# Optimization experiments

Measured on AMD Instinct MI355X. Metric: run time of the kernel, lower is better.

## Reference

```python
import math
import jax, jax.numpy as jnp
from jax import lax

D_MODEL = 1024
BATCH = 8
SEQ = 2048
DEPTH = 4
DEC_BATCH = 128
DEC_SEQ = 8
PAST_LEN = 16384

N_MIXERS = 3
N_LAYERS_A = (DEPTH + 2) // 3
N_LAYERS_B = (DEPTH + 1) // 3
N_LAYERS_C = DEPTH // 3
D_FF = 4 * D_MODEL
CONV_W = 4
NORM_EPS = 1e-6

D_LRU = D_MODEL
LRU_BLOCKS = 8
LRU_BLOCK = D_LRU // LRU_BLOCKS
LRU_C = 8.0

D_SSM = 2 * D_MODEL
SSM_HEADDIM = 64
SSM_HEADS = D_SSM // SSM_HEADDIM
SSM_GROUPS = 8
SSM_HPG = SSM_HEADS // SSM_GROUPS
SSM_STATE = 128
SSM_CONV_DIM = D_SSM + 2 * SSM_GROUPS * SSM_STATE
SSM_IN = D_SSM + SSM_CONV_DIM + SSM_HEADS
SSM_CHUNK = 128
SSM_NORM_EPS = 1e-5

RWKV_HEAD = 64
RWKV_HEADS = D_MODEL // RWKV_HEAD
D_DECAY_LORA = 64
D_AAA_LORA = 64
D_GATE_LORA = 128
GN_EPS = 64e-5


def rmsnorm(x, w):
    xf = x.astype(jnp.float32)
    y = xf * lax.rsqrt(jnp.mean(xf * xf, axis=-1, keepdims=True) + NORM_EPS)
    return (y * w.astype(jnp.float32)).astype(x.dtype)


def causal_conv(x, buf, w, b):
    L = x.shape[1]
    xp = jnp.concatenate([buf.astype(x.dtype), x], axis=1)
    y = b + xp[:, 0:L] * w[0]
    for k in range(1, CONV_W):
        y = y + xp[:, k:k + L] * w[k]
    return y, xp[:, -(CONV_W - 1):]


def _lin_combine(e1, e2):
    a1, b1 = e1
    a2, b2 = e2
    return a1 * a2, a2 * b1 + b2


def rglru_mixer(u, conv_buf, h0, start_pos, w_in, conv_w, conv_b, w_r, b_r, w_i, b_i, lam, w_out):
    bsz, L, _ = u.shape
    f32 = jnp.float32
    xb, gate = jnp.split(u @ w_in, 2, axis=-1)
    xc, new_buf = causal_conv(xb, conv_buf, conv_w, conv_b)
    xblk = xc.reshape(bsz, L, LRU_BLOCKS, LRU_BLOCK)
    r = jax.nn.sigmoid(jnp.einsum("blhi,hij->blhj", xblk, w_r).reshape(bsz, L, D_LRU) + b_r)
    i = jax.nn.sigmoid(jnp.einsum("blhi,hij->blhj", xblk, w_i).reshape(bsz, L, D_LRU) + b_i)
    log_a = -LRU_C * r.astype(f32) * jax.nn.softplus(-lam.astype(f32))
    reset = ((start_pos + jnp.arange(L)) == 0)[None, :, None]
    a = jnp.where(reset, 0.0, jnp.exp(log_a))
    mult = jnp.where(reset, 1.0, jnp.sqrt(-jnp.expm1(2.0 * log_a)))
    bterm = mult * (i * xc).astype(f32)
    bterm = bterm.at[:, 0].add(a[:, 0] * h0.astype(f32))
    _, h = lax.associative_scan(_lin_combine, (a, bterm), axis=1)
    y = (h * jax.nn.gelu(gate.astype(f32))).astype(u.dtype)
    return y @ w_out, new_buf, h[:, -1].astype(h0.dtype)


def ssd_chunked(x, dt, A, B, C, s0):
    f32 = jnp.float32
    bsz, L = x.shape[:2]
    q = SSM_CHUNK if L % SSM_CHUNK == 0 else L
    nc = L // q
    xc = x.reshape(bsz, nc, q, SSM_GROUPS, SSM_HPG, SSM_HEADDIM).astype(f32)
    dtc = dt.reshape(bsz, nc, q, SSM_GROUPS, SSM_HPG).astype(f32)
    Bc = B.reshape(bsz, nc, q, SSM_GROUPS, SSM_STATE).astype(f32)
    Cc = C.reshape(bsz, nc, q, SSM_GROUPS, SSM_STATE).astype(f32)
    acs = jnp.cumsum(dtc * A, axis=2)
    xdt = xc * dtc[..., None]
    seg = acs[:, :, :, None] - acs[:, :, None, :]
    mask = jnp.tril(jnp.ones((q, q), bool))[:, :, None, None]
    Ldec = jnp.exp(jnp.where(mask, seg, -jnp.inf))
    CB = jnp.einsum("bcign,bcjgn->bcijg", Cc, Bc)
    y_diag = jnp.einsum("bcijg,bcijge,bcjgep->bcigep", CB, Ldec, xdt)
    decay_end = jnp.exp(acs[:, :, -1:] - acs)
    st = jnp.einsum("bcjgn,bcjge,bcjgep->bcgepn", Bc, decay_end, xdt)
    chunk_decay = jnp.exp(acs[:, :, -1])

    def step(s, inp):
        dec, st_c = inp
        return s * dec[..., None, None] + st_c, s

    s_fin, s_start = lax.scan(step, s0.astype(f32),
                              (jnp.moveaxis(chunk_decay, 1, 0), jnp.moveaxis(st, 1, 0)))
    s_start = jnp.moveaxis(s_start, 0, 1)
    y_off = jnp.einsum("bcign,bcige,bcgepn->bcigep", Cc, jnp.exp(acs), s_start)
    y = (y_diag + y_off).reshape(bsz, L, SSM_GROUPS, SSM_HPG, SSM_HEADDIM)
    return y, s_fin


def mamba2_mixer(u, conv_buf, ssm0, w_in, conv_w, conv_b, dt_bias, a_log, d_skip, norm_w, w_out):
    bsz, L, _ = u.shape
    f32 = jnp.float32
    z, xbc, dt = jnp.split(u @ w_in, [D_SSM, D_SSM + SSM_CONV_DIM], axis=-1)
    xbc, new_buf = causal_conv(xbc, conv_buf, conv_w, conv_b)
    xbc = jax.nn.silu(xbc)
    xs, Bm, Cm = jnp.split(xbc, [D_SSM, D_SSM + SSM_GROUPS * SSM_STATE], axis=-1)
    xs = xs.reshape(bsz, L, SSM_GROUPS, SSM_HPG, SSM_HEADDIM)
    Bm = Bm.reshape(bsz, L, SSM_GROUPS, SSM_STATE)
    Cm = Cm.reshape(bsz, L, SSM_GROUPS, SSM_STATE)
    dt = jax.nn.softplus(dt.astype(f32) + dt_bias.astype(f32)).reshape(bsz, L, SSM_GROUPS, SSM_HPG)
    A = -jnp.exp(a_log.astype(f32)).reshape(SSM_GROUPS, SSM_HPG)
    s0 = ssm0.reshape(bsz, SSM_GROUPS, SSM_HPG, SSM_HEADDIM, SSM_STATE)
    y, s_fin = ssd_chunked(xs, dt, A, Bm, Cm, s0)
    y = y + d_skip.astype(f32).reshape(SSM_GROUPS, SSM_HPG, 1) * xs.astype(f32)
    yg = (y.reshape(bsz, L, D_SSM) * jax.nn.silu(z.astype(f32))).reshape(bsz, L, SSM_GROUPS, D_SSM // SSM_GROUPS)
    yg = yg * lax.rsqrt(jnp.mean(yg * yg, axis=-1, keepdims=True) + SSM_NORM_EPS)
    yg = (yg.reshape(bsz, L, D_SSM) * norm_w.astype(f32)).astype(u.dtype)
    s_fin = s_fin.reshape(bsz, SSM_HEADS, SSM_HEADDIM, SSM_STATE).astype(ssm0.dtype)
    return yg @ w_out, new_buf, s_fin


def rwkv7_mixer(u, shift0, wkv0, mu, w_rkv, w0, w_w1, w_w2, a0, w_a1, w_a2, w_g1, w_g2,
                k_k, k_a, r_k, lnx_w, lnx_b, w_out):
    bsz, L, _ = u.shape
    f32 = jnp.float32
    prev = jnp.concatenate([shift0[:, None].astype(u.dtype), u[:, :-1]], axis=1)
    xm = u[None] + (prev - u)[None] * mu[:, None, None, :]
    r, k, v = jnp.einsum("sbld,sde->sble", xm[:3], w_rkv)
    xw, xa, xg = xm[3], xm[4], xm[5]
    w_log = -jax.nn.softplus(-(w0 + jnp.tanh(xw @ w_w1) @ w_w2)) - 0.5
    decay = jnp.exp(-jnp.exp(w_log.astype(f32)))
    a = jax.nn.sigmoid(a0 + (xa @ w_a1) @ w_a2)
    g = jax.nn.sigmoid(xg @ w_g1) @ w_g2

    def heads(t):
        return t.reshape(bsz, L, RWKV_HEADS, RWKV_HEAD).astype(f32)

    kk = heads(k * k_k)
    kk = kk / jnp.maximum(jnp.linalg.norm(kk, axis=-1, keepdims=True), 1e-12)
    k = k * (1.0 + (a - 1.0) * k_a)
    r_h, k_h, v_h, a_h, w_h = heads(r), heads(k), heads(v), heads(a), heads(decay)

    def step(S, inp):
        r_t, k_t, v_t, kk_t, a_t, w_t = inp
        sa = jnp.einsum("bhvk,bhk->bhv", S, kk_t)
        S = (S * w_t[:, :, None, :] - sa[..., None] * (kk_t * a_t)[:, :, None, :]
             + v_t[..., None] * k_t[:, :, None, :])
        return S, jnp.einsum("bhvk,bhk->bhv", S, r_t)

    seq = tuple(jnp.moveaxis(t, 1, 0) for t in (r_h, k_h, v_h, kk, a_h, w_h))
    S_fin, o = lax.scan(step, wkv0.astype(f32), seq)
    o = jnp.moveaxis(o, 0, 1)
    mean = jnp.mean(o, axis=-1, keepdims=True)
    var = jnp.mean(jnp.square(o - mean), axis=-1, keepdims=True)
    o = ((o - mean) * lax.rsqrt(var + GN_EPS)).reshape(bsz, L, D_MODEL) * lnx_w + lnx_b
    bonus = (jnp.sum(r_h * k_h * r_k, axis=-1, keepdims=True) * v_h).reshape(bsz, L, D_MODEL)
    out = ((o + bonus) * g).astype(u.dtype)
    return out @ w_out, u[:, -1], S_fin.astype(wkv0.dtype)


def sqrelu_mlp(u, w1, w2):
    return jnp.square(jax.nn.relu(u @ w1)) @ w2


def run_trunk(x, lru_conv, lru_h, ssm_conv, ssm_state, rw_shift, rw_wkv, start_pos, p):
    n_lc, n_lh, n_sc, n_ss, n_rs, n_rw = [], [], [], [], [], []
    ia = ib = ic = 0
    for layer in range(DEPTH):
        u = rmsnorm(x, p["norm_mix"][layer])
        kind = layer % N_MIXERS
        if kind == 0:
            out, cb, h = rglru_mixer(u, lru_conv[ia], lru_h[ia], start_pos,
                                     p["lru_w_in"][ia], p["lru_conv_w"][ia], p["lru_conv_b"][ia],
                                     p["lru_w_r"][ia], p["lru_b_r"][ia], p["lru_w_i"][ia], p["lru_b_i"][ia],
                                     p["lru_lambda"][ia], p["lru_w_out"][ia])
            n_lc.append(cb)
            n_lh.append(h)
            ia += 1
        elif kind == 1:
            out, cb, s = mamba2_mixer(u, ssm_conv[ib], ssm_state[ib],
                                      p["ssm_w_in"][ib], p["ssm_conv_w"][ib], p["ssm_conv_b"][ib],
                                      p["ssm_dt_bias"][ib], p["ssm_a_log"][ib], p["ssm_d"][ib],
                                      p["ssm_norm_w"][ib], p["ssm_w_out"][ib])
            n_sc.append(cb)
            n_ss.append(s)
            ib += 1
        else:
            out, sh, S = rwkv7_mixer(u, rw_shift[ic], rw_wkv[ic],
                                     p["rwkv_mu"][ic], p["rwkv_w_rkv"][ic], p["rwkv_w0"][ic],
                                     p["rwkv_w_w1"][ic], p["rwkv_w_w2"][ic], p["rwkv_a0"][ic],
                                     p["rwkv_w_a1"][ic], p["rwkv_w_a2"][ic], p["rwkv_w_g1"][ic],
                                     p["rwkv_w_g2"][ic], p["rwkv_k_k"][ic], p["rwkv_k_a"][ic],
                                     p["rwkv_r_k"][ic], p["rwkv_lnx_w"][ic], p["rwkv_lnx_b"][ic],
                                     p["rwkv_w_out"][ic])
            n_rs.append(sh)
            n_rw.append(S)
            ic += 1
        x = x + out.astype(x.dtype)
        x = x + sqrelu_mlp(rmsnorm(x, p["norm_ffn"][layer]), p["ffn_w1"][layer], p["ffn_w2"][layer]).astype(x.dtype)
# ... rest of the reference not shown
```

## Files before the change

### kernel.hip

```cpp
#include <hip/hip_runtime.h>
#include <hip/hip_cooperative_groups.h>
#include <stdint.h>
#include <stdio.h>
#include <string.h>
namespace cg = cooperative_groups;

typedef unsigned short bf16_t;
typedef __attribute__((ext_vector_type(8))) short bf16x8;
typedef __attribute__((ext_vector_type(16))) float f32x16;

#define DI __device__ __forceinline__

constexpr int T_ = 17408;
constexpr int TP_ = 16384;
constexpr int NTHR = 256;
constexpr int MT_ = T_ / 128;

enum {
  I_XP = 0, I_XS, I_ST_LC, I_ST_LH, I_ST_SC, I_ST_SS, I_ST_RS, I_ST_RW,
  I_NMIX, I_NFFN, I_NFIN,
  I_LRU_WIN, I_LRU_CW, I_LRU_CB, I_LRU_WR, I_LRU_BR, I_LRU_WI, I_LRU_BI, I_LRU_LAM, I_LRU_WOUT,
  I_SSM_WIN, I_SSM_CW, I_SSM_CB, I_SSM_DTB, I_SSM_ALOG, I_SSM_D, I_SSM_NW, I_SSM_WOUT,
  I_RW_MU, I_RW_WRKV, I_RW_W0, I_RW_WW1, I_RW_WW2, I_RW_A0, I_RW_WA1, I_RW_WA2, I_RW_WG1, I_RW_WG2,
  I_RW_KK, I_RW_KA, I_RW_RK, I_RW_LNW, I_RW_LNB, I_RW_WOUT,
// ... 364 lines not shown
        const float la = -8.f * rg * spl;
        const float xc = bf2f(XC[(size_t)row * 1024 + ch]);
        const bool reset = (row < TP_) && ((row & 2047) == 0);
        const float a = reset ? 0.f : __expf(la);
        const float mult = reset ? 1.f : sqrtf(fmaxf(-expm1f(2.f * la), 0.f));
        AA[(size_t)row * 1024 + ch] = a;
        BBp[(size_t)row * 1024 + ch] = mult * ig * xc;
      }
  } else {
#pragma unroll
    for (int mi = 0; mi < 2; ++mi)
#pragma unroll
      for (int ni = 0; ni < 2; ++ni)
#pragma unroll
        for (int r = 0; r < 16; ++r) {
          const int row = m0 + wm * 64 + mi * 32 + (r & 3) + 8 * (r >> 2) + 4 * hh;
          const int col = n0 + wn * 64 + ni * 32 + r32;
          epi_elem<EPI>(j, row, col, acc[mi][ni][r]);
          if ((r & 7) == 7) __builtin_amdgcn_sched_barrier(0);
        }
  }
}

constexpr int DSLOT = 24576;
template <int EPI>
DI void gemm_tile_dma(const GJob& j, int m0, int n0, int k0, int k1, char* smem, unsigned* wflag = nullptr, unsigned epoch = 0u) {
  const int tid = TIDX, lane = tid & 63, w = tid >> 6;
  const int wm = w >> 1, wn = w & 1, r32 = lane & 31, hh = lane >> 5;
  f32x16 acc[2][4];
#pragma unroll
  for (int a = 0; a < 2; ++a)
#pragma unroll
    for (int b = 0; b < 4; ++b)
#pragma unroll
      for (int r = 0; r < 16; ++r) acc[a][b][r] = 0.f;
  const int nk = k1 - k0;
  const int dr = lane >> 2;
  const int dc = (lane & 3) ^ ((lane >> 4) & 3);
  const int nlim = j.nvalid - 1;
  const size_t kofs = (size_t)k0 * 32 + dc * 8;
  const bf16_t* gA0 = j.A + (size_t)(m0 + 32 * w + dr) * j.lda + kofs;
  const bf16_t* gA1 = j.A + (size_t)(m0 + 32 * w + 16 + dr) * j.lda + kofs;
  const bf16_t* gB0 = j.Bt + (size_t)min(n0 + 64 * w + dr, nlim) * j.ldb + kofs;
  const bf16_t* gB1 = j.Bt + (size_t)min(n0 + 64 * w + 16 + dr, nlim) * j.ldb + kofs;
  const bf16_t* gB2 = j.Bt + (size_t)min(n0 + 64 * w + 32 + dr, nlim) * j.ldb + kofs;
  const bf16_t* gB3 = j.Bt + (size_t)min(n0 + 64 * w + 48 + dr, nlim) * j.ldb + kofs;
  char* ldsA = smem + (2 * w) * 1024 + lane * 16;
  char* ldsB = smem + 8192 + (4 * w) * 1024 + lane * 16;
  const unsigned lbase = (unsigned)(unsigned long long)(LAS char*)smem;
  const int fsw = (r32 >> 2) & 3;
  const unsigned pa = (unsigned)((wm * 64 + r32) * 64), pb = (unsigned)(8192 + (wn * 128 + r32) * 64);
  const unsigned po0 = (unsigned)(((hh) ^ fsw) * 16), po1 = (unsigned)(((2 + hh) ^ fsw) * 16);

#define ISSUE(kt, slot)                                                                          \
  {                                                                                              \
    const int ko_ = (kt) * 32;                                                                   \
    char* la_ = ldsA + (slot) * DSLOT; char* lb_ = ldsB + (slot) * DSLOT;                        \
    __builtin_amdgcn_global_load_lds((const unsigned*)(gA0 + ko_), (unsigned*)(la_), 16, 0, 0);  \
    __builtin_amdgcn_global_load_lds((const unsigned*)(gA1 + ko_), (unsigned*)(la_ + 1024), 16, 0, 0); \
    __builtin_amdgcn_global_load_lds((const unsigned*)(gB0 + ko_), (unsigned*)(lb_), 16, 0, 0);  \
    __builtin_amdgcn_global_load_lds((const unsigned*)(gB1 + ko_), (unsigned*)(lb_ + 1024), 16, 0, 0); \
    __builtin_amdgcn_global_load_lds((const unsigned*)(gB2 + ko_), (unsigned*)(lb_ + 2048), 16, 0, 0); \
    __builtin_amdgcn_global_load_lds((const unsigned*)(gB3 + ko_), (unsigned*)(lb_ + 3072), 16, 0, 0); \
  }

  asm volatile("s_waitcnt vmcnt(0)" ::: "memory");
  const int last = nk - 1;
  ISSUE(0, 0);
  { const int t1 = min(1, last); ISSUE(t1, 1); }
  int sl_r = 0, sl_w = 2;
#pragma unroll 1
  for (int i = 0; i < nk; ++i) {
    asm volatile("s_waitcnt vmcnt(6)" ::: "memory");
    __builtin_amdgcn_s_barrier();
    { const int t2 = min(i + 2, last); ISSUE(t2, sl_w); }
    const unsigned sl = lbase + (unsigned)(sl_r * DSLOT);
    sl_r = (sl_r == 2) ? 0 : sl_r + 1;
    sl_w = (sl_w == 2) ? 0 : sl_w + 1;
    bf16x8 a00, a10, a01, a11, b00, b10, b20, b30, b01, b11, b21, b31;
    const unsigned aA0 = sl + pa + po0, aB0 = sl + pb + po0, aA1 = sl + pa + po1, aB1 = sl + pb + po1;
    asm volatile("ds_read_b128 %0, %1" : "=v"(a00) : "v"(aA0));
    asm volatile("ds_read_b128 %0, %1 offset:2048" : "=v"(a10) : "v"(aA0));
    asm volatile("ds_read_b128 %0, %1" : "=v"(b00) : "v"(aB0));
    asm volatile("ds_read_b128 %0, %1 offset:2048" : "=v"(b10) : "v"(aB0));
    asm volatile("ds_read_b128 %0, %1 offset:4096" : "=v"(b20) : "v"(aB0));
    asm volatile("ds_read_b128 %0, %1 offset:6144" : "=v"(b30) : "v"(aB0));
    asm volatile("ds_read_b128 %0, %1" : "=v"(a01) : "v"(aA1));
    asm volatile("ds_read_b128 %0, %1 offset:2048" : "=v"(a11) : "v"(aA1));
    asm volatile("ds_read_b128 %0, %1" : "=v"(b01) : "v"(aB1));
    asm volatile("ds_read_b128 %0, %1 offset:2048" : "=v"(b11) : "v"(aB1));
    asm volatile("ds_read_b128 %0, %1 offset:4096" : "=v"(b21) : "v"(aB1));
    asm volatile("ds_read_b128 %0, %1 offset:6144" : "=v"(b31) : "v"(aB1));
    asm volatile("s_waitcnt lgkmcnt(0)" : "+v"(a00), "+v"(a10), "+v"(b00), "+v"(b10), "+v"(b20), "+v"(b30),
                 "+v"(a01), "+v"(a11), "+v"(b01), "+v"(b11), "+v"(b21), "+v"(b31) :: "memory");
    acc[0][0] = mfma32(a00, b00, acc[0][0]);
    acc[0][1] = mfma32(a00, b10, acc[0][1]);
    acc[0][2] = mfma32(a00, b20, acc[0][2]);
    acc[0][3] = mfma32(a00, b30, acc[0][3]);
    acc[1][0] = mfma32(a10, b00, acc[1][0]);
    acc[1][1] = mfma32(a10, b10, acc[1][1]);
    acc[1][2] = mfma32(a10, b20, acc[1][2]);
    acc[1][3] = mfma32(a10, b30, acc[1][3]);
    acc[0][0] = mfma32(a01, b01, acc[0][0]);
    acc[0][1] = mfma32(a01, b11, acc[0][1]);
    acc[0][2] = mfma32(a01, b21, acc[0][2]);
    acc[0][3] = mfma32(a01, b31, acc[0][3]);
    acc[1][0] = mfma32(a11, b01, acc[1][0]);
    acc[1][1] = mfma32(a11, b11, acc[1][1]);
    acc[1][2] = mfma32(a11, b21, acc[1][2]);
    acc[1][3] = mfma32(a11, b31, acc[1][3]);
  }
  asm volatile("s_waitcnt vmcnt(0)" ::: "memory");
  __builtin_amdgcn_s_barrier();
#undef ISSUE
  if (wflag) {
    if (threadIdx.x == 0) {
      unsigned sp = 0;
      while (xb_ld(wflag) != epoch) { __builtin_amdgcn_s_sleep(1); if (++sp > (1u << 24)) break; }
      __builtin_amdgcn_fence(__ATOMIC_ACQUIRE, "agent");
      asm volatile("s_waitcnt vmcnt(0)" ::: "memory");
    }
    __syncthreads();
  }

  if (EPI == EPI_GATES) {
    const bf16_t* XC = (const bf16_t*)j.o1;
    float* AA = (float*)j.o0;
    float* BBp = AA + (size_t)T_ * 1024;
#pragma unroll
    for (int g = 0; g < 2; ++g) {
      const int ch = (n0 >> 8) * 128 + wn * 64 + g * 32 + r32;
      const float br = j.x0[ch], bi = j.x1[ch];
      const float spl = softplusf_(-j.x2[ch]);
#pragma unroll
      for (int mi = 0; mi < 2; ++mi)
#pragma unroll
        for (int r = 0; r < 16; ++r) {
          const int row = m0 + wm * 64 + mi * 32 + (r & 3) + 8 * (r >> 2) + 4 * hh;
          const float rg = sigmoidf_(acc[mi][2 * g][r] + br);
          const float ig = sigmoidf_(acc[mi][2 * g + 1][r] + bi);
          const float la = -8.f * rg * spl;
          const float xc = bf2f(XC[(size_t)row * 1024 + ch]);
          const bool reset = (row < TP_) && ((row & 2047) == 0);
          const float a = reset ? 0.f : __expf(la);
          const float mult = reset ? 1.f : sqrtf(fmaxf(-expm1f(2.f * la), 0.f));
          AA[(size_t)row * 1024 + ch] = a;
          BBp[(size_t)row * 1024 + ch] = mult * ig * xc;
        }
    }
  } else {
#pragma unroll
    for (int mi = 0; mi < 2; ++mi)
#pragma unroll
      for (int ni = 0; ni < 4; ++ni)
#pragma unroll
        for (int r = 0; r < 16; ++r) {
          const int row = m0 + wm * 64 + mi * 32 + (r & 3) + 8 * (r >> 2) + 4 * hh;
          const int col = n0 + wn * 128 + ni * 32 + r32;
          epi_elem<EPI>(j, row, col, acc[mi][ni][r]);
        }
    if (EPI == EPI_SSM_XBC) {
      if (n0 + wn * 128 == 4096) {
        const float dtb = j.x0[r32];
#pragma unroll
        for (int mi = 0; mi < 2; ++mi)
#pragma unroll
          for (int r = 0; r < 16; ++r) {
// ... 290 lines not shown
    } else {
      const int u = idx - nP; const int ch = u & 1023, s = u >> 10;
      float h = p.in[I_ST_LH][((size_t)ia * 128 + s) * 1024 + ch];
      const size_t base = ((size_t)TP_ + s * 8) * 1024 + ch;
#pragma unroll
      for (int q = 0; q < 8; ++q) {
        const size_t o = base + (size_t)q * 1024;
        h = AA[o] * h + BB[o];
        GT[o] = f2bf(h * bf2f(GT[o]));
      }
      p.out[O_LH_S + ((size_t)ia * 128 + s) * 1024 + ch] = h;
    }
  }
}

DI void ssd_item(const Params& p, char* smem, int seq, int h) {
  const int tid = TIDX, lane = tid & 63, w = tid >> 6, r32 = lane & 31, hh = lane >> 5;
  bf16_t* Cs = (bf16_t*)smem;
  bf16_t* Bs = Cs + 64 * 136;
  bf16_t* Sb = Bs + 64 * 136;
  bf16_t* Xt = Sb + 64 * 136;
  bf16_t* Btr = Xt + 64 * 72;
  float* dts = (float*)(Btr + 128 * 72);
  float* acs = dts + 64;
  bf16_t* Ws = Bs;
  const bf16_t* XBC = (const bf16_t*)(p.ws + SB_XBC);
  const float* DT = (const float*)(p.ws + SB_DT);
  bf16_t* Y = (bf16_t*)(p.ws + SB_Y);
  const bool prompt = seq < 8;
  const int nchunk = prompt ? 32 : 1, Lv = prompt ? 64 : 8;
  const int tbase = prompt ? seq * 2048 : TP_ + (seq - 8) * 8;
  const int g = h >> 2;
  const float Ah = -__expf(p.in[I_SSM_ALOG][h]);
  const float Dh = p.in[I_SSM_D][h];
  f32x16 accS[2];
  {
    const float* s0 = p.in[I_ST_SS] + ((size_t)(seq - 8) * 32 + h) * 64 * 128;
#pragma unroll
    for (int mi = 0; mi < 2; ++mi)
#pragma unroll
      for (int r = 0; r < 16; ++r) {
        const int prow = mi * 32 + (r & 3) + 8 * (r >> 2) + 4 * hh, n = 32 * w + r32;
        accS[mi][r] = prompt ? 0.f : s0[(size_t)prow * 128 + n];
      }
  }
  __syncthreads();
#pragma unroll
  for (int mi = 0; mi < 2; ++mi)
#pragma unroll
    for (int r = 0; r < 16; ++r) {
      const int prow = mi * 32 + (r & 3) + 8 * (r >> 2) + 4 * hh, n = 32 * w + r32;
      Sb[prow * 136 + n] = f2bf(accS[mi][r]);
    }
  for (int c = 0; c < nchunk; ++c) {
    const int t0 = tbase + c * 64;
    __syncthreads();
    if (tid < 64) {
      const float dtv = (tid < Lv) ? DT[(size_t)(t0 + tid) * 32 + h] : 0.f;
      float x = dtv * Ah;
#pragma unroll
      for (int o = 1; o < 64; o <<= 1) { const float y = __shfl_up(x, o, 64); if (lane >= o) x += y; }
      dts[tid] = dtv; acs[tid] = x;
    }
    __syncthreads();
    const float aend = acs[63];
#pragma unroll
    for (int i = 0; i < 4; ++i) {
      const int id = tid + 256 * i, row = id >> 4, ch = id & 15;
      uint4 cv = make_uint4(0, 0, 0, 0), bv = make_uint4(0, 0, 0, 0);
      if (row < Lv) {
        const bf16_t* src = XBC + (size_t)(t0 + row) * 4096 + g * 128 + ch * 8;
        bv = *(const uint4*)(src + 2048);
        cv = *(const uint4*)(src + 3072);
      }
      *(uint4*)(Cs + row * 136 + ch * 8) = cv;
      *(uint4*)(Bs + row * 136 + ch * 8) = bv;
      float f[8]; unpack8(bv, f);
      const float sc = __expf(aend - acs[row]);
#pragma unroll
      for (int e = 0; e < 8; ++e) Btr[(ch * 8 + e) * 72 + row] = f2bf(f[e] * sc);
    }
#pragma unroll
    for (int i = 0; i < 2; ++i) {
      const int id = tid + 256 * i, row = id >> 3, ch = id & 7;
      uint4 xv = make_uint4(0, 0, 0, 0);
      if (row < Lv) xv = *(const uint4*)(XBC + (size_t)(t0 + row) * 4096 + h * 64 + ch * 8);
      float f[8]; unpack8(xv, f);
      const float sc = dts[row];
#pragma unroll
      for (int e = 0; e < 8; ++e) Xt[(ch * 8 + e) * 72 + row] = f2bf(f[e] * sc);
    }
    __syncthreads();
    const int it = w >> 1, jt = w & 1;
    f32x16 cb;
#pragma unroll
    for (int r = 0; r < 16; ++r) cb[r] = 0.f;
    if (jt <= it) {
#pragma unroll
      for (int ks = 0; ks < 8; ++ks) {
        bf16x8 a = *(const bf16x8*)(Cs + (it * 32 + r32) * 136 + ks * 16 + hh * 8);
        bf16x8 b = *(const bf16x8*)(Bs + (jt * 32 + r32) * 136 + ks * 16 + hh * 8);
        cb = mfma32(a, b, cb);
      }
    }
    __syncthreads();
    {
      const int jj = jt * 32 + r32; const float aj = acs[jj];
#pragma unroll
      for (int r = 0; r < 16; ++r) {
        const int ii = it * 32 + (r & 3) + 8 * (r >> 2) + 4 * hh;
        const float v = (jj <= ii) ? cb[r] * __expf(acs[ii] - aj) : 0.f;
        Ws[ii * 72 + jj] = f2bf(v);
      }
    }
    __syncthreads();
    {
      const int pt = w & 1;
      f32x16 yd, yo;
#pragma unroll
      for (int r = 0; r < 16; ++r) { yd[r] = 0.f; yo[r] = 0.f; }
#pragma unroll
      for (int ks = 0; ks < 4; ++ks) {
        bf16x8 a = *(const bf16x8*)(Ws + (it * 32 + r32) * 72 + ks * 16 + hh * 8);
        bf16x8 b = *(const bf16x8*)(Xt + (pt * 32 + r32) * 72 + ks * 16 + hh * 8);
        yd = mfma32(a, b, yd);
      }
#pragma unroll
      for (int ks = 0; ks < 8; ++ks) {
        bf16x8 a = *(const bf16x8*)(Cs + (it * 32 + r32) * 136 + ks * 16 + hh * 8);
        bf16x8 b = *(const bf16x8*)(Sb + (pt * 32 + r32) * 136 + ks * 16 + hh * 8);
        yo = mfma32(a, b, yo);
      }
      const int pp = pt * 32 + r32;
#pragma unroll
      for (int r = 0; r < 16; ++r) {
        const int ii = it * 32 + (r & 3) + 8 * (r >> 2) + 4 * hh;
        if (ii < Lv) {
          const size_t t = (size_t)(t0 + ii);
          const float xv = bf2f(XBC[t * 4096 + h * 64 + pp]);
          const float yv = yd[r] + __expf(acs[ii]) * yo[r] + Dh * xv;
          Y[t * 2048 + h * 64 + pp] = f2bf(yv);
        }
      }
    }
    {
      const float dec = __expf(aend);
#pragma unroll
      for (int mi = 0; mi < 2; ++mi)
#pragma unroll
        for (int r = 0; r < 16; ++r) accS[mi][r] *= dec;
#pragma unroll
      for (int ks = 0; ks < 4; ++ks) {
        bf16x8 b = *(const bf16x8*)(Btr + (32 * w + r32) * 72 + ks * 16 + hh * 8);
        bf16x8 a0 = *(const bf16x8*)(Xt + (r32) * 72 + ks * 16 + hh * 8);
        bf16x8 a1 = *(const bf16x8*)(Xt + (32 + r32) * 72 + ks * 16 + hh * 8);
        accS[0] = mfma32(a0, b, accS[0]);
        accS[1] = mfma32(a1, b, accS[1]);
      }
    }
    __syncthreads();
#pragma unroll
    for (int mi = 0; mi < 2; ++mi)
#pragma unroll
      for (int r = 0; r < 16; ++r) {
        const int prow = mi * 32 + (r & 3) + 8 * (r >> 2) + 4 * hh, n = 32 * w + r32;
        Sb[prow * 136 + n] = f2bf(accS[mi][r]);
      }
  }
  float* dst = prompt ? (p.out + O_SS_P + ((size_t)seq * 32 + h) * 64 * 128)
                      : (p.out + O_SS_S + ((size_t)(seq - 8) * 32 + h) * 64 * 128);
#pragma unroll
  for (int mi = 0; mi < 2; ++mi)
#pragma unroll
    for (int r = 0; r < 16; ++r) {
      const int prow = mi * 32 + (r & 3) + 8 * (r >> 2) + 4 * hh, n = 32 * w + r32;
      dst[(size_t)prow * 128 + n] = accS[mi][r];
    }
}

DI void ph_ssd(const Params& p, char* smem) {
  const int G = gridDim.x, bid = blockIdx.x;
  int it = bid, step = G;
  if (G >= 512) { if (bid < 256) { step = 1 << 30; } else { step = G - 256; } }
#pragma nounroll
  for (; it < 256 + 4096; it += step) {
    const int seq = (it < 256) ? (it >> 5) : (8 + ((it - 256) >> 5));
    ssd_item(p, smem, seq, it & 31);
  }
}

DI void ph_gnorm(const Params& p) {
  const int tid_ = TIDX; const int lane = tid_ & 63;
  const int gw = blockIdx.x * 4 + (tid_ >> 6), nw = gridDim.x * 4;
  bf16_t* Y = (bf16_t*)(p.ws + SB_Y);
  const float* nwt = p.in[I_SSM_NW];
  for (int item = gw; item < T_ * 8; item += 2 * nw) {
    const int item2 = item + nw; const bool v2 = item2 < T_ * 8;
    bf16_t* yp1 = Y + (size_t)(item >> 3) * 2048 + (item & 7) * 256 + lane * 4;
    bf16_t* yp2 = Y + (size_t)((v2 ? item2 : item) >> 3) * 2048 + ((v2 ? item2 : item) & 7) * 256 + lane * 4;
    const uint2 a = *(const uint2*)yp1; const uint2 b = *(const uint2*)yp2;
    float f[4], g[4]; unpack4(a, f); unpack4(b, g);
    const float ss1 = wave_sum(f[0] * f[0] + f[1] * f[1] + f[2] * f[2] + f[3] * f[3]);
    const float ss2 = wave_sum(g[0] * g[0] + g[1] * g[1] + g[2] * g[2] + g[3] * g[3]);
    const float r1 = rsqrtf(ss1 * (1.f / 256.f) + 1e-5f), r2 = rsqrtf(ss2 * (1.f / 256.f) + 1e-5f);
    const float4 w1 = *(const float4*)(nwt + (item & 7) * 256 + lane * 4);
    const float4 w2 = *(const float4*)(nwt + ((v2 ? item2 : item) & 7) * 256 + lane * 4);
    *(uint2*)yp1 = make_uint2(pack2(f[0] * r1 * w1.x, f[1] * r1 * w1.y), pack2(f[2] * r1 * w1.z, f[3] * r1 * w1.w));
    if (v2) *(uint2*)yp2 = make_uint2(pack2(g[0] * r2 * w2.x, g[1] * r2 * w2.y), pack2(g[2] * r2 * w2.z, g[3] * r2 * w2.w));
  }
}

template <int LPR>
DI void wkv_item(const Params& p, char* smem, int seq, int head, int part) {
  constexpr int ROWS = 256 / LPR, KPL = 64 / LPR;
  const int tid = TIDX;
  float* sR = (float*)smem;
  float* sK = sR + 2048;
  float* sKK = sK + 2048;
  float* sBB = sKK + 2048;
  float* sW = sBB + 2048;
  float* sV = sW + 2048;
  float* sO = sV + 2048;
  const bf16_t* R = (const bf16_t*)(p.ws + SC_R);
  const bf16_t* K = (const bf16_t*)(p.ws + SC_K);
  const bf16_t* V = (const bf16_t*)(p.ws + SC_V);
  const bf16_t* AAc = (const bf16_t*)(p.ws + SC_AA);
  const float* WD = (const float*)(p.ws + SC_WD);
  bf16_t* O = (bf16_t*)(p.ws + SC_O);
  const bool prompt = seq < 8;
  const int nch = prompt ? 64 : 1, nvalid = prompt ? 32 : 8;
  const int tbase = prompt ? seq * 2048 : TP_ + (seq - 8) * 8;
  const int row_l = tid / LPR, q = tid % LPR, row = part * ROWS + row_l;
  float S[KPL];
  {
    const float* s0 = p.in[I_ST_RW] + (((size_t)(seq - 8) * 16 + head) * 64 + row) * 64 + q * KPL;
#pragma unroll
    for (int e = 0; e < KPL; ++e) S[e] = prompt ? 0.f : s0[e];
  }
  const int pst = tid >> 3, pk0 = (tid & 7) * 8, pcol = head * 64 + pk0;
  float kk8[8], ka8[8];
  load8f(p.in[I_RW_KK] + pcol, kk8);
  load8f(p.in[I_RW_KA] + pcol, ka8);
  for (int c = 0; c < nch; ++c) {
    const int t0 = tbase + c * 32;
    __syncthreads();
    if (pst < nvalid) {
      const size_t o = (size_t)(t0 + pst) * 1024 + pcol;
      float r8[8], k8[8], v8[8], a8[8], w8[8];
      unpack8(*(const uint4*)(R + o), r8);
      unpack8(*(const uint4*)(K + o), k8);
      unpack8(*(const uint4*)(V + o), v8);
      unpack8(*(const uint4*)(AAc + o), a8);
      load8f(WD + o, w8);
      float kr[8], ss = 0.f;
#pragma unroll
      for (int e = 0; e < 8; ++e) { kr[e] = k8[e] * kk8[e]; ss += kr[e] * kr[e]; }
      ss = red_lanes<8>(ss);
      const float inv = 1.f / fmaxf(sqrtf(ss), 1e-12f);
      float kp[8], bb[8];
#pragma unroll
      for (int e = 0; e < 8; ++e) { kr[e] *= inv; kp[e] = k8[e] * (1.f + (a8[e] - 1.f) * ka8[e]); bb[e] = kr[e] * a8[e]; }
      const int lo = pst * 64 + pk0;
      store8f(sR + lo, r8); store8f(sK + lo, kp); store8f(sKK + lo, kr); store8f(sBB + lo, bb);
      store8f(sW + lo, w8); store8f(sV + lo, v8);
    }
    __syncthreads();
    for (int st = 0; st < nvalid; ++st) {
      const int lo = st * 64 + q * KPL;
      float kk[KPL], ww[KPL], bb[KPL], kp[KPL], rr[KPL];
#pragma unroll
      for (int e = 0; e < KPL; e += 4) {
        const float4 a = *(const float4*)(sKK + lo + e); kk[e] = a.x; kk[e + 1] = a.y; kk[e + 2] = a.z; kk[e + 3] = a.w;
        const float4 b = *(const float4*)(sW + lo + e); ww[e] = b.x; ww[e + 1] = b.y; ww[e + 2] = b.z; ww[e + 3] = b.w;
        const float4 d = *(const float4*)(sBB + lo + e); bb[e] = d.x; bb[e + 1] = d.y; bb[e + 2] = d.z; bb[e + 3] = d.w;
        const float4 f = *(const float4*)(sK + lo + e); kp[e] = f.x; kp[e + 1] = f.y; kp[e + 2] = f.z; kp[e + 3] = f.w;
        const float4 g = *(const float4*)(sR + lo + e); rr[e] = g.x; rr[e + 1] = g.y; rr[e + 2] = g.z; rr[e + 3] = g.w;
      }
      const float vv = sV[st * 64 + row];
      float sa = 0.f;
#pragma unroll
      for (int e = 0; e < KPL; ++e) sa += S[e] * kk[e];
      sa = red_lanes<LPR>(sa);
      float oo = 0.f;
#pragma unroll
      for (int e = 0; e < KPL; ++e) {
        S[e] = S[e] * ww[e] - sa * bb[e] + vv * kp[e];
        oo += S[e] * rr[e];
      }
      oo = red_lanes<LPR>(oo);
      if (q == 0) sO[st * ROWS + row_l] = oo;
    }
    __syncthreads();
    for (int i = tid; i < nvalid * ROWS; i += NTHR) {
      const int st = i / ROWS, rr = i % ROWS;
      O[(size_t)(t0 + st) * 1024 + head * 64 + part * ROWS + rr] = f2bf(sO[i]);
    }
  }
  float* dst = prompt ? (p.out + O_RW_P + (((size_t)seq * 16 + head) * 64 + row) * 64 + q * KPL)
                      : (p.out + O_RW_S + (((size_t)(seq - 8) * 16 + head) * 64 + row) * 64 + q * KPL);
#pragma unroll
  for (int e = 0; e < KPL; ++e) dst[e] = S[e];
}

template <int LPR>
DI void ph_wkv(const Params& p, char* smem) {
  constexpr int NPART = 64 / (256 / LPR);
  const int G = gridDim.x, bid = blockIdx.x;
  const int nP = 128 * NPART, nS = 2048 * NPART;
  for (int it = bid; it < nP + nS; it += G) {
    int seq, head, part;
    if (it < nP) { part = it % NPART; const int sh = it / NPART; seq = sh >> 4; head = sh & 15; }
    else { const int u = it - nP; part = u % NPART; const int sh = u / NPART; seq = 8 + (sh >> 4); head = sh & 15; }
    wkv_item<LPR>(p, smem, seq, head, part);
  }
}

DI void ph_wkv_post(const Params& p) {
  const int tid_ = TIDX; const int lane = tid_ & 63;
  const int gw = blockIdx.x * 4 + (tid_ >> 6), nw = gridDim.x * 4;
  const bf16_t* __restrict__ R = (const bf16_t*)(p.ws + SC_R);
  const bf16_t* __restrict__ K = (const bf16_t*)(p.ws + SC_K);
  const bf16_t* __restrict__ V = (const bf16_t*)(p.ws + SC_V);
  const bf16_t* __restrict__ AAc = (const bf16_t*)(p.ws + SC_AA);
  const bf16_t* __restrict__ Gg = (const bf16_t*)(p.ws + SC_G);
  const bf16_t* __restrict__ O = (const bf16_t*)(p.ws + SC_O);
  bf16_t* __restrict__ U = (bf16_t*)(p.ws + W_U);
#pragma unroll 2
  for (int item = gw; item < T_ * 4; item += nw) {
    const int t = item >> 2, col = (item & 3) * 256 + lane * 4;
    const size_t o = (size_t)t * 1024 + col;
    float ov[4], rv[4], kv[4], av[4], vv[4], gv[4];
    unpack4(*(const uint2*)(O + o), ov); unpack4(*(const uint2*)(R + o), rv); unpack4(*(const uint2*)(K + o), kv);
    unpack4(*(const uint2*)(AAc + o), av); unpack4(*(const uint2*)(V + o), vv); unpack4(*(const uint2*)(Gg + o), gv);
    const float4 lw = *(const float4*)(p.in[I_RW_LNW] + col), lb = *(const float4*)(p.in[I_RW_LNB] + col);
    const float4 ka = *(const float4*)(p.in[I_RW_KA] + col), rk = *(const float4*)(p.in[I_RW_RK] + col);
    const float lwv[4] = {lw.x, lw.y, lw.z, lw.w}, lbv[4] = {lb.x, lb.y, lb.z, lb.w};
    const float kav[4] = {ka.x, ka.y, ka.z, ka.w}, rkv[4] = {rk.x, rk.y, rk.z, rk.w};
    const float mean = red_lanes<16>(ov[0] + ov[1] + ov[2] + ov[3]) * (1.f / 64.f);
    float d[4], s2 = 0.f, s3 = 0.f;
#pragma unroll
    for (int e = 0; e < 4; ++e) {
      d[e] = ov[e] - mean; s2 += d[e] * d[e];
      const float kp = kv[e] * (1.f + (av[e] - 1.f) * kav[e]);
      s3 += rv[e] * kp * rkv[e];
    }
    s2 = red_lanes<16>(s2); s3 = red_lanes<16>(s3);
    const float rs = rsqrtf(s2 * (1.f / 64.f) + 64e-5f);
    float y[4];
#pragma unroll
    for (int e = 0; e < 4; ++e) y[e] = (d[e] * rs * lwv[e] + lbv[e] + s3 * vv[e]) * gv[e];
    *(uint2*)(U + o) = make_uint2(pack2(y[0], y[1]), pack2(y[2], y[3]));
  }
}

constexpr int NPH = 40;
#ifndef REP_GEMM
#define REP_GEMM 1
#endif
#ifndef REP_SSD
#define REP_SSD 1
#endif
#ifndef REP_WKV
#define REP_WKV 1
#endif
#ifndef REP_MISC
#define REP_MISC 1
#endif
// ... 86 lines not shown
        int toff = 0; gemm_run<EPI_SSM_XBC, false>(j, 17, toff, smem, VBLOCK());
      });
      PHR(REP_MISC, (ph_conv<4096, true>((const bf16_t*)(p.ws + SB_XBCP), (bf16_t*)(p.ws + SB_XBC),
                              p.in[I_SSM_CW], p.in[I_SSM_CB], p.in[I_ST_SC],
                              p.out + O_SC_P, p.out + O_SC_S)));
      PHR(REP_SSD, ph_ssd(p, smem));
      PH({
        GJob j = mkjob(U, 1024, wt + WB_Z, 1024, 1024, 2048);
        j.o0 = p.ws + SB_Y;
        int toff = 0; gemm_run<EPI_SSM_Z, false>(j, 8, toff, smem, VBLOCK());
      });
      PH(ph_gnorm(p));
      PH({
        GJob j = mkjob((const bf16_t*)(p.ws + SB_Y), 2048, wt + WB_OUT, 2048, 2048, 1024);
        j.o0 = X;
        gemm_streamk<EPI_RESID>(j, 4, smem, VBLOCK(), (unsigned*)(p.ws + W_BAR) + 4096, (unsigned)(layer * 2 + 1));
      });
    } else {
      PHR(REP_GEMM, {
        int toff = 0;
        for (int s = 0; s < 3; ++s) {
          GJob j = mkjob(U, 1024, wt + WC_RKV + (size_t)s * 1024 * 1024, 1024, 1024, 1024);
          j.A2 = (const bf16_t*)(p.ws + SC_UP); j.mu = p.in[I_RW_MU] + s * 1024;
          j.o0 = p.ws + SC_R + (size_t)s * SZ_TD2; j.ldo = 1024; j.act = 0;
          gemm_run<EPI_ST, true>(j, 8, toff, smem, VBLOCK());
        }
        for (int s = 0; s < 3; ++s) {
          const int nv = (s == 2) ? 128 : 64;
          GJob j = mkjob(U, 1024, wt + WC_L1 + (size_t)s * 64 * 1024, 1024, 1024, nv);
          j.A2 = (const bf16_t*)(p.ws + SC_UP); j.mu = p.in[I_RW_MU] + (3 + s) * 1024;
          j.o0 = p.ws + SC_LH + (size_t)s * 64 * 2; j.ldo = 256; j.act = (s == 0) ? 1 : (s == 2 ? 2 : 0);
          gemm_run<EPI_ST, true>(j, 1, toff, smem, VBLOCK());
        }
      });
      PHR(REP_GEMM, {
        int toff = 0;
        const bf16_t* LH = (const bf16_t*)(p.ws + SC_LH);
        {
          GJob j = mkjob(LH, 256, wt + WC_W2, 64, 64, 1024);
          j.o0 = p.ws + SC_WD; j.x0 = p.in[I_RW_W0];
          gemm_run<EPI_DECAY, false>(j, 4, toff, smem, VBLOCK());
        }
        {
          GJob j = mkjob(LH + 64, 256, wt + WC_A2, 64, 64, 1024);
          j.o0 = p.ws + SC_AA; j.x0 = p.in[I_RW_A0];
          gemm_run<EPI_SIGB, false>(j, 4, toff, smem, VBLOCK());
        }
        {
          GJob j = mkjob(LH + 128, 256, wt + WC_G2, 128, 128, 1024);
          j.o0 = p.ws + SC_G; j.ldo = 1024; j.act = 0;
          gemm_run<EPI_ST, false>(j, 4, toff, smem, VBLOCK());
        }
      });
      PHR(REP_WKV, ph_wkv<16>(p, smem));
      PHR(REP_MISC, ph_wkv_post(p));
      PH({
        GJob j = mkjob(U, 1024, wt + WC_OUT, 1024, 1024, 1024);
        j.o0 = X;
        gemm_streamk<EPI_RESID>(j, 4, smem, VBLOCK(), (unsigned*)(p.ws + W_BAR) + 4096, (unsigned)(layer * 2 + 1));
      });
    }
    PHR(REP_MISC, ph_rmsnorm(p, 0, p.in[I_NFFN] + layer * 1024));
    PHR(REP_GEMM, {
      GJob j = mkjob(U, 1024, wt + WF_1 + (size_t)layer * 4096 * 1024, 1024, 1024, 4096);
      j.o0 = p.ws + S_HB;
      int toff = 0; gemm_run<EPI_FFN1, false>(j, 16, toff, smem, VBLOCK());
    });
    PH({
      GJob j = mkjob((const bf16_t*)(p.ws + S_HB), 4096, wt + WF_2 + (size_t)layer * 4096 * 1024, 4096, 4096, 1024);
      j.o0 = X;
      gemm_streamk<EPI_RESID>(j, 4, smem, VBLOCK(), (unsigned*)(p.ws + W_BAR) + 4096, (unsigned)(layer * 2 + 2));
    });
  }
  PH_LAST(ph_rmsnorm(p, 2, p.in[I_NFIN]));
#undef PH
#undef PH_LAST
}

extern "C" void kernel_launch(void* const* d_in, const int* in_sizes, int n_in, void* d_out, int out_size,
                              void* d_ws, size_t ws_size, hipStream_t stream) {
  Params p;
  memset(&p, 0, sizeof(p));
  for (int i = 0; i < N_IN; ++i) p.in[i] = (const float*)d_in[i];
  p.out = (float*)d_out;
  p.ws = (char*)d_ws;
  p.ph_begin = 0;
  p.ph_end = 1000;
  static int grid_blocks = 0;
  if (!grid_blocks) {
    int dev = 0, cus = 0, per_cu = 0;
    hipGetDevice(&dev);
    hipDeviceGetAttribute(&cus, hipDeviceAttributeMultiprocessorCount, dev);
    hipOccupancyMaxActiveBlocksPerMultiprocessor(&per_cu, mega, NTHR, 0);
    if (per_cu > 2) per_cu = 2;
    if (per_cu < 1) per_cu = 1;
    grid_blocks = cus * per_cu;
  }
  if (ws_size < (size_t)536870912) fprintf(stderr, "workspace too small: %zu\n", ws_size);
  (void)hipMemsetAsync((char*)d_ws + W_BAR, 0, (4096 + 1024) * 4, stream);
  void* args[] = {&p};
  hipError_t e = hipLaunchCooperativeKernel((void*)mega, dim3(grid_blocks), dim3(NTHR), args, 0, stream);
  if (e != hipSuccess) fprintf(stderr, "cooperative launch failed: %s (grid %d)\n", hipGetErrorString(e), grid_blocks);
}
```

Baseline: 6.368 ms.

## Interleave GEMM DMA with MFMAs, prefetch SSD/WKV chunks, retune WKV work split

The GEMM main loop now spreads the six global-to-LDS loads for the next tile between the MFMA instructions, using sched barriers to keep them in place, so memory issue overlaps with compute. The SSD and WKV chunk loops prefetch the next chunk's inputs into registers while the current chunk is processed. The WKV inner step is software-pipelined with double-buffered LDS reads and split accumulators. WKV prompt items switch from 16 to 8 lanes per row, and decode items run as a single part with 4 lanes per row instead of being split into parts. These changes raise register pressure and shift how WKV work is balanced across blocks.

```diff
diff --git a/kernel.hip b/kernel.hip
--- a/kernel.hip
+++ b/kernel.hip
@@ -440,17 +440,15 @@
   const unsigned pa = (unsigned)((wm * 64 + r32) * 64), pb = (unsigned)(8192 + (wn * 128 + r32) * 64);
   const unsigned po0 = (unsigned)(((hh) ^ fsw) * 16), po1 = (unsigned)(((2 + hh) ^ fsw) * 16);
 
+#define DMA1(gp, lp) __builtin_amdgcn_global_load_lds((const unsigned*)(gp), (unsigned*)(lp), 16, 0, 0)
 #define ISSUE(kt, slot)                                                                          \
   {                                                                                              \
     const int ko_ = (kt) * 32;                                                                   \
     char* la_ = ldsA + (slot) * DSLOT; char* lb_ = ldsB + (slot) * DSLOT;                        \
-    __builtin_amdgcn_global_load_lds((const unsigned*)(gA0 + ko_), (unsigned*)(la_), 16, 0, 0);  \
-    __builtin_amdgcn_global_load_lds((const unsigned*)(gA1 + ko_), (unsigned*)(la_ + 1024), 16, 0, 0); \
-    __builtin_amdgcn_global_load_lds((const unsigned*)(gB0 + ko_), (unsigned*)(lb_), 16, 0, 0);  \
-    __builtin_amdgcn_global_load_lds((const unsigned*)(gB1 + ko_), (unsigned*)(lb_ + 1024), 16, 0, 0); \
-    __builtin_amdgcn_global_load_lds((const unsigned*)(gB2 + ko_), (unsigned*)(lb_ + 2048), 16, 0, 0); \
-    __builtin_amdgcn_global_load_lds((const unsigned*)(gB3 + ko_), (unsigned*)(lb_ + 3072), 16, 0, 0); \
-  }
+    DMA1(gA0 + ko_, la_); DMA1(gA1 + ko_, la_ + 1024);                                           \
+    DMA1(gB0 + ko_, lb_); DMA1(gB1 + ko_, lb_ + 1024); DMA1(gB2 + ko_, lb_ + 2048); DMA1(gB3 + ko_, lb_ + 3072); \
+  }
+#define SB_ __builtin_amdgcn_sched_barrier(0)
 
   asm volatile("s_waitcnt vmcnt(0)" ::: "memory");
   const int last = nk - 1;
@@ -461,7 +459,8 @@
   for (int i = 0; i < nk; ++i) {
     asm volatile("s_waitcnt vmcnt(6)" ::: "memory");
     __builtin_amdgcn_s_barrier();
-    { const int t2 = min(i + 2, last); ISSUE(t2, sl_w); }
+    const int ko2 = min(i + 2, last) * 32;
+    char* la2 = ldsA + sl_w * DSLOT; char* lb2 = ldsB + sl_w * DSLOT;
     const unsigned sl = lbase + (unsigned)(sl_r * DSLOT);
     sl_r = (sl_r == 2) ? 0 : sl_r + 1;
     sl_w = (sl_w == 2) ? 0 : sl_w + 1;
@@ -479,28 +478,36 @@
     asm volatile("ds_read_b128 %0, %1 offset:2048" : "=v"(b11) : "v"(aB1));
     asm volatile("ds_read_b128 %0, %1 offset:4096" : "=v"(b21) : "v"(aB1));
     asm volatile("ds_read_b128 %0, %1 offset:6144" : "=v"(b31) : "v"(aB1));
+    DMA1(gA0 + ko2, la2);
     asm volatile("s_waitcnt lgkmcnt(0)" : "+v"(a00), "+v"(a10), "+v"(b00), "+v"(b10), "+v"(b20), "+v"(b30),
                  "+v"(a01), "+v"(a11), "+v"(b01), "+v"(b11), "+v"(b21), "+v"(b31) :: "memory");
     acc[0][0] = mfma32(a00, b00, acc[0][0]);
     acc[0][1] = mfma32(a00, b10, acc[0][1]);
     acc[0][2] = mfma32(a00, b20, acc[0][2]);
+    SB_; DMA1(gA1 + ko2, la2 + 1024); SB_;
     acc[0][3] = mfma32(a00, b30, acc[0][3]);
     acc[1][0] = mfma32(a10, b00, acc[1][0]);
     acc[1][1] = mfma32(a10, b10, acc[1][1]);
+    SB_; DMA1(gB0 + ko2, lb2); SB_;
     acc[1][2] = mfma32(a10, b20, acc[1][2]);
     acc[1][3] = mfma32(a10, b30, acc[1][3]);
     acc[0][0] = mfma32(a01, b01, acc[0][0]);
+    SB_; DMA1(gB1 + ko2, lb2 + 1024); SB_;
     acc[0][1] = mfma32(a01, b11, acc[0][1]);
     acc[0][2] = mfma32(a01, b21, acc[0][2]);
     acc[0][3] = mfma32(a01, b31, acc[0][3]);
+    SB_; DMA1(gB2 + ko2, lb2 + 2048); SB_;
     acc[1][0] = mfma32(a11, b01, acc[1][0]);
     acc[1][1] = mfma32(a11, b11, acc[1][1]);
     acc[1][2] = mfma32(a11, b21, acc[1][2]);
+    SB_; DMA1(gB3 + ko2, lb2 + 3072); SB_;
     acc[1][3] = mfma32(a11, b31, acc[1][3]);
   }
   asm volatile("s_waitcnt vmcnt(0)" ::: "memory");
   __builtin_amdgcn_s_barrier();
 #undef ISSUE
+#undef DMA1
+#undef SB_
   if (wflag) {
     if (threadIdx.x == 0) {
       unsigned sp = 0;
@@ -897,11 +904,40 @@
       const int prow = mi * 32 + (r & 3) + 8 * (r >> 2) + 4 * hh, n = 32 * w + r32;
       Sb[prow * 136 + n] = f2bf(accS[mi][r]);
     }
+  uint4 pc0, pc1, pc2, pc3, pb0, pb1, pb2, pb3, px0, px1;
+  float pdt = 0.f;
+  const uint4 z4 = make_uint4(0, 0, 0, 0);
+  pc0 = pc1 = pc2 = pc3 = pb0 = pb1 = pb2 = pb3 = px0 = px1 = z4;
+#define SSD_LD_CB(i, t0_)                                                                  \
+  { const int id_ = tid + 256 * i, row_ = id_ >> 4, ch_ = id_ & 15;                        \
+    pc##i = z4; pb##i = z4;                                                                \
+    if (row_ < Lv) { const bf16_t* src_ = XBC + (size_t)((t0_) + row_) * 4096 + g * 128 + ch_ * 8; \
+      pb##i = *(const uint4*)(src_ + 2048); pc##i = *(const uint4*)(src_ + 3072); } }
+#define SSD_LD_X(i, t0_)                                                                   \
+  { const int id_ = tid + 256 * i, row_ = id_ >> 3, ch_ = id_ & 7;                         \
+    px##i = z4;                                                                            \
+    if (row_ < Lv) px##i = *(const uint4*)(XBC + (size_t)((t0_) + row_) * 4096 + h * 64 + ch_ * 8); }
+#define SSD_ISSUE(t0_)                                                                     \
+  { SSD_LD_CB(0, t0_) SSD_LD_CB(1, t0_) SSD_LD_CB(2, t0_) SSD_LD_CB(3, t0_) SSD_LD_X(0, t0_) SSD_LD_X(1, t0_) \
+    pdt = (tid < Lv && tid < 64) ? DT[(size_t)((t0_) + tid) * 32 + h] : 0.f; }
+#define SSD_ST_CB(i)                                                                       \
+  { const int id_ = tid + 256 * i, row_ = id_ >> 4, ch_ = id_ & 15;                        \
+    *(uint4*)(Cs + row_ * 136 + ch_ * 8) = pc##i;                                          \
+    *(uint4*)(Bs + row_ * 136 + ch_ * 8) = pb##i;                                          \
+    float f_[8]; unpack8(pb##i, f_);                                                       \
+    const float sc_ = __expf(aend - acs[row_]);                                            \
+    _Pragma("unroll") for (int e = 0; e < 8; ++e) Btr[(ch_ * 8 + e) * 72 + row_] = f2bf(f_[e] * sc_); }
+#define SSD_ST_X(i)                                                                        \
+  { const int id_ = tid + 256 * i, row_ = id_ >> 3, ch_ = id_ & 7;                         \
+    float f_[8]; unpack8(px##i, f_);                                                       \
+    const float sc_ = dts[row_];                                                           \
+    _Pragma("unroll") for (int e = 0; e < 8; ++e) Xt[(ch_ * 8 + e) * 72 + row_] = f2bf(f_[e] * sc_); }
+  SSD_ISSUE(tbase);
   for (int c = 0; c < nchunk; ++c) {
     const int t0 = tbase + c * 64;
     __syncthreads();
     if (tid < 64) {
-      const float dtv = (tid < Lv) ? DT[(size_t)(t0 + tid) * 32 + h] : 0.f;
+      const float dtv = pdt;
       float x = dtv * Ah;
 #pragma unroll
       for (int o = 1; o < 64; o <<= 1) { const float y = __shfl_up(x, o, 64); if (lane >= o) x += y; }
@@ -909,32 +945,8 @@
     }
     __syncthreads();
     const float aend = acs[63];
-#pragma unroll
-    for (int i = 0; i < 4; ++i) {
-      const int id = tid + 256 * i, row = id >> 4, ch = id & 15;
-      uint4 cv = make_uint4(0, 0, 0, 0), bv = make_uint4(0, 0, 0, 0);
-      if (row < Lv) {
-        const bf16_t* src = XBC + (size_t)(t0 + row) * 4096 + g * 128 + ch * 8;
-        bv = *(const uint4*)(src + 2048);
-        cv = *(const uint4*)(src + 3072);
-      }
-      *(uint4*)(Cs + row * 136 + ch * 8) = cv;
-      *(uint4*)(Bs + row * 136 + ch * 8) = bv;
-      float f[8]; unpack8(bv, f);
-      const float sc = __expf(aend - acs[row]);
-#pragma unroll
-      for (int e = 0; e < 8; ++e) Btr[(ch * 8 + e) * 72 + row] = f2bf(f[e] * sc);
-    }
-#pragma unroll
-    for (int i = 0; i < 2; ++i) {
-      const int id = tid + 256 * i, row = id >> 3, ch = id & 7;
-      uint4 xv = make_uint4(0, 0, 0, 0);
-      if (row < Lv) xv = *(const uint4*)(XBC + (size_t)(t0 + row) * 4096 + h * 64 + ch * 8);
-      float f[8]; unpack8(xv, f);
-      const float sc = dts[row];
-#pragma unroll
-      for (int e = 0; e < 8; ++e) Xt[(ch * 8 + e) * 72 + row] = f2bf(f[e] * sc);
-    }
+    SSD_ST_CB(0) SSD_ST_CB(1) SSD_ST_CB(2) SSD_ST_CB(3) SSD_ST_X(0) SSD_ST_X(1)
+    if (c + 1 < nchunk) { SSD_ISSUE(t0 + 64); }
     __syncthreads();
     const int it = w >> 1, jt = w & 1;
     f32x16 cb;
@@ -1023,6 +1035,11 @@
     }
 }
 
+#undef SSD_LD_CB
+#undef SSD_LD_X
+#undef SSD_ISSUE
+#undef SSD_ST_CB
+#undef SSD_ST_X
 DI void ph_ssd(const Params& p, char* smem) {
   const int G = gridDim.x, bid = blockIdx.x;
   int it = bid, step = G;
@@ -1057,7 +1074,7 @@
 
 template <int LPR>
 DI void wkv_item(const Params& p, char* smem, int seq, int head, int part) {
-  constexpr int ROWS = 256 / LPR, KPL = 64 / LPR;
+  constexpr int ROWS = 256 / LPR, KPL = 64 / LPR, NV4 = KPL / 4;
   const int tid = TIDX;
   float* sR = (float*)smem;
   float* sK = sR + 2048;
@@ -1066,11 +1083,11 @@
   float* sW = sBB + 2048;
   float* sV = sW + 2048;
   float* sO = sV + 2048;
-  const bf16_t* R = (const bf16_t*)(p.ws + SC_R);
-  const bf16_t* K = (const bf16_t*)(p.ws + SC_K);
-  const bf16_t* V = (const bf16_t*)(p.ws + SC_V);
-  const bf16_t* AAc = (const bf16_t*)(p.ws + SC_AA);
-  const float* WD = (const float*)(p.ws + SC_WD);
+  const bf16_t* __restrict__ R = (const bf16_t*)(p.ws + SC_R);
+  const bf16_t* __restrict__ K = (const bf16_t*)(p.ws + SC_K);
+  const bf16_t* __restrict__ V = (const bf16_t*)(p.ws + SC_V);
+  const bf16_t* __restrict__ AAc = (const bf16_t*)(p.ws + SC_AA);
+  const float* __restrict__ WD = (const float*)(p.ws + SC_WD);
   bf16_t* O = (bf16_t*)(p.ws + SC_O);
   const bool prompt = seq < 8;
   const int nch = prompt ? 64 : 1, nvalid = prompt ? 32 : 8;
@@ -1083,20 +1100,27 @@
     for (int e = 0; e < KPL; ++e) S[e] = prompt ? 0.f : s0[e];
   }
   const int pst = tid >> 3, pk0 = (tid & 7) * 8, pcol = head * 64 + pk0;
+  const bool pact = pst < nvalid;
   float kk8[8], ka8[8];
   load8f(p.in[I_RW_KK] + pcol, kk8);
   load8f(p.in[I_RW_KA] + pcol, ka8);
+  uint4 qr = make_uint4(0, 0, 0, 0), qk = qr, qv = qr, qa = qr;
+  float4 qw0 = make_float4(0.f, 0.f, 0.f, 0.f), qw1 = qw0;
+#define WKV_ISSUE(c_)                                                       \
+  if (pact) {                                                               \
+    const size_t o_ = (size_t)(tbase + (c_) * 32 + pst) * 1024 + pcol;      \
+    qr = *(const uint4*)(R + o_); qk = *(const uint4*)(K + o_);             \
+    qv = *(const uint4*)(V + o_); qa = *(const uint4*)(AAc + o_);           \
+    qw0 = *(const float4*)(WD + o_); qw1 = *(const float4*)(WD + o_ + 4);   \
+  }
+  WKV_ISSUE(0);
   for (int c = 0; c < nch; ++c) {
     const int t0 = tbase + c * 32;
     __syncthreads();
-    if (pst < nvalid) {
-      const size_t o = (size_t)(t0 + pst) * 1024 + pcol;
-      float r8[8], k8[8], v8[8], a8[8], w8[8];
-      unpack8(*(const uint4*)(R + o), r8);
-      unpack8(*(const uint4*)(K + o), k8);
-      unpack8(*(const uint4*)(V + o), v8);
-      unpack8(*(const uint4*)(AAc + o), a8);
-      load8f(WD + o, w8);
+    if (pact) {
+      float r8[8], k8[8], v8[8], a8[8];
+      unpack8(qr, r8); unpack8(qk, k8); unpack8(qv, v8); unpack8(qa, a8);
+      const float w8[8] = {qw0.x, qw0.y, qw0.z, qw0.w, qw1.x, qw1.y, qw1.z, qw1.w};
       float kr[8], ss = 0.f;
 #pragma unroll
       for (int e = 0; e < 8; ++e) { kr[e] = k8[e] * kk8[e]; ss += kr[e] * kr[e]; }
@@ -1110,30 +1134,53 @@
       store8f(sW + lo, w8); store8f(sV + lo, v8);
     }
     __syncthreads();
-    for (int st = 0; st < nvalid; ++st) {
-      const int lo = st * 64 + q * KPL;
-      float kk[KPL], ww[KPL], bb[KPL], kp[KPL], rr[KPL];
-#pragma unroll
-      for (int e = 0; e < KPL; e += 4) {
-        const float4 a = *(const float4*)(sKK + lo + e); kk[e] = a.x; kk[e + 1] = a.y; kk[e + 2] = a.z; kk[e + 3] = a.w;
-        const float4 b = *(const float4*)(sW + lo + e); ww[e] = b.x; ww[e + 1] = b.y; ww[e + 2] = b.z; ww[e + 3] = b.w;
-        const float4 d = *(const float4*)(sBB + lo + e); bb[e] = d.x; bb[e + 1] = d.y; bb[e + 2] = d.z; bb[e + 3] = d.w;
-        const float4 f = *(const float4*)(sK + lo + e); kp[e] = f.x; kp[e + 1] = f.y; kp[e + 2] = f.z; kp[e + 3] = f.w;
-        const float4 g = *(const float4*)(sR + lo + e); rr[e] = g.x; rr[e + 1] = g.y; rr[e + 2] = g.z; rr[e + 3] = g.w;
-      }
-      const float vv = sV[st * 64 + row];
-      float sa = 0.f;
-#pragma unroll
-      for (int e = 0; e < KPL; ++e) sa += S[e] * kk[e];
-      sa = red_lanes<LPR>(sa);
-      float oo = 0.f;
-#pragma unroll
-      for (int e = 0; e < KPL; ++e) {
-        S[e] = S[e] * ww[e] - sa * bb[e] + vv * kp[e];
-        oo += S[e] * rr[e];
-      }
-      oo = red_lanes<LPR>(oo);
-      if (q == 0) sO[st * ROWS + row_l] = oo;
+    if (c + 1 < nch) { WKV_ISSUE(c + 1); }
+#define WKV_LOADV(P, st_)                                                                      \
+    {                                                                                          \
+      const int lo_ = (st_) * 64 + q * KPL;                                                    \
+      _Pragma("unroll") for (int e = 0; e < NV4; ++e) {                                        \
+        P##kk[e] = *(const float4*)(sKK + lo_ + 4 * e); P##ww[e] = *(const float4*)(sW + lo_ + 4 * e); \
+        P##bb[e] = *(const float4*)(sBB + lo_ + 4 * e); P##kp[e] = *(const float4*)(sK + lo_ + 4 * e); \
+        P##rr[e] = *(const float4*)(sR + lo_ + 4 * e);                                         \
+      }                                                                                        \
+      P##vv = sV[(st_) * 64 + row];                                                            \
+    }
+#define WKV_STEP(P, st_)                                                                       \
+    {                                                                                          \
+      float sa0 = 0.f, sa1 = 0.f;                                                              \
+      _Pragma("unroll") for (int e = 0; e < NV4; ++e) {                                        \
+        sa0 += S[4 * e] * P##kk[e].x + S[4 * e + 2] * P##kk[e].z;                              \
+        sa1 += S[4 * e + 1] * P##kk[e].y + S[4 * e + 3] * P##kk[e].w;                          \
+      }                                                                                        \
+      const float sa = red_lanes<LPR>(sa0 + sa1);                                              \
+      float o0 = 0.f, o1 = 0.f;                                                                \
+      _Pragma("unroll") for (int e = 0; e < NV4; ++e) {                                        \
+        S[4 * e] = S[4 * e] * P##ww[e].x - sa * P##bb[e].x + P##vv * P##kp[e].x;               \
+        S[4 * e + 1] = S[4 * e + 1] * P##ww[e].y - sa * P##bb[e].y + P##vv * P##kp[e].y;       \
+        S[4 * e + 2] = S[4 * e + 2] * P##ww[e].z - sa * P##bb[e].z + P##vv * P##kp[e].z;       \
+        S[4 * e + 3] = S[4 * e + 3] * P##ww[e].w - sa * P##bb[e].w + P##vv * P##kp[e].w;       \
+        o0 += S[4 * e] * P##rr[e].x + S[4 * e + 2] * P##rr[e].z;                               \
+        o1 += S[4 * e + 1] * P##rr[e].y + S[4 * e + 3] * P##rr[e].w;                           \
+      }                                                                                        \
+      const float oo = red_lanes<LPR>(o0 + o1);                                                \
+      if (q == 0) sO[(st_) * ROWS + row_l] = oo;                                               \
+    }
+    {
+      float4 Akk[NV4], Aww[NV4], Abb[NV4], Akp[NV4], Arr[NV4]; float Avv;
+      float4 Bkk[NV4], Bww[NV4], Bbb[NV4], Bkp[NV4], Brr[NV4]; float Bvv;
+      if (LPR <= 4) {
+#pragma unroll 1
+        for (int st = 0; st < nvalid; ++st) { WKV_LOADV(A, st); WKV_STEP(A, st); }
+      } else {
+        WKV_LOADV(A, 0);
+#pragma unroll 1
+        for (int st = 0; st < nvalid; st += 2) {
+          WKV_LOADV(B, st + 1);
+          WKV_STEP(A, st);
+          if (st + 2 < nvalid) { WKV_LOADV(A, st + 2); }
+          WKV_STEP(B, st + 1);
+        }
+      }
     }
     __syncthreads();
     for (int i = tid; i < nvalid * ROWS; i += NTHR) {
@@ -1141,23 +1188,29 @@
       O[(size_t)(t0 + st) * 1024 + head * 64 + part * ROWS + rr] = f2bf(sO[i]);
     }
   }
+#undef WKV_ISSUE
+#undef WKV_LOADV
+#undef WKV_STEP
   float* dst = prompt ? (p.out + O_RW_P + (((size_t)seq * 16 + head) * 64 + row) * 64 + q * KPL)
                       : (p.out + O_RW_S + (((size_t)(seq - 8) * 16 + head) * 64 + row) * 64 + q * KPL);
 #pragma unroll
   for (int e = 0; e < KPL; ++e) dst[e] = S[e];
 }
 
-template <int LPR>
+template <int LPRP>
 DI void ph_wkv(const Params& p, char* smem) {
-  constexpr int NPART = 64 / (256 / LPR);
+  constexpr int NPART = 64 / (256 / LPRP);
   const int G = gridDim.x, bid = blockIdx.x;
-  const int nP = 128 * NPART, nS = 2048 * NPART;
-  for (int it = bid; it < nP + nS; it += G) {
-    int seq, head, part;
-    if (it < nP) { part = it % NPART; const int sh = it / NPART; seq = sh >> 4; head = sh & 15; }
-    else { const int u = it - nP; part = u % NPART; const int sh = u / NPART; seq = 8 + (sh >> 4); head = sh & 15; }
-    wkv_item<LPR>(p, smem, seq, head, part);
-  }
+  const int nP = 128 * NPART;
+#pragma nounroll
+  for (int it = bid; it < nP; it += G) {
+    const int part = it % NPART, sh = it / NPART;
+    wkv_item<LPRP>(p, smem, sh >> 4, sh & 15, part);
+  }
+  const int nS = 2048;
+  const int first = (bid + G - (nP % G)) % G;
+#pragma nounroll
+  for (int it = first; it < nS; it += G) wkv_item<4>(p, smem, 8 + (it >> 4), it & 15, 0);
 }
 
 DI void ph_wkv_post(const Params& p) {
@@ -1350,7 +1403,7 @@
           gemm_run<EPI_ST, false>(j, 4, toff, smem, VBLOCK());
         }
       });
-      PHR(REP_WKV, ph_wkv<16>(p, smem));
+      PHR(REP_WKV, ph_wkv<8>(p, smem));
       PHR(REP_MISC, ph_wkv_post(p));
       PH({
         GJob j = mkjob(U, 1024, wt + WC_OUT, 1024, 1024, 1024);
```

After: 6.179 ms. -3.0%, faster.
